# Kernel tuning notes

Measured on AMD Instinct MI355X. Metric: run time of the kernel, lower is better.

## Reference

```python
import math
import jax, jax.numpy as jnp
from jax import lax

D_MODEL = 1024
BATCH = 8
SEQ = 8192
DEPTH = 2

D_FF = 2816
N_EVEN = (DEPTH + 1) // 2
N_ODD = DEPTH // 2
S5_WIDTH = D_MODEL // 2
S5_GROUP = 16
S5_GROUPS = S5_WIDTH // S5_GROUP
S5_STATE = 64
GLA_HEADS = 4
GLA_DK = D_MODEL // 4 // GLA_HEADS
GLA_DV = D_MODEL // 2 // GLA_HEADS
GLA_RANK = 16
GLA_GATE_NORM = 16.0
RET_HEADS = 8
RET_DK = D_MODEL // RET_HEADS
RET_DV = 2 * D_MODEL // RET_HEADS
ROPE_BASE = 10000.0
CHUNK = 64
EPS = 1e-6

AB_IN = S5_WIDTH + 2 * GLA_HEADS * GLA_DK + 2 * GLA_HEADS * GLA_DV + 2 * GLA_RANK
AB_OUT = S5_WIDTH + GLA_HEADS * GLA_DV
RET_IN = 2 * RET_HEADS * RET_DK + 2 * RET_HEADS * RET_DV
RET_OUT = RET_HEADS * RET_DV


def rmsnorm(x, g):
    xf = x.astype(jnp.float32)
    y = xf * lax.rsqrt(jnp.mean(xf * xf, axis=-1, keepdims=True) + EPS)
    return (y * g.astype(jnp.float32)).astype(x.dtype)


def head_rmsnorm(o, g):
    y = o * lax.rsqrt(jnp.mean(o * o, axis=-1, keepdims=True) + EPS)
    return y * g.astype(jnp.float32).reshape(o.shape[-2], o.shape[-1])


def swiglu_ffn(h, w1, w2):
    gate, up = jnp.split(h @ w1, 2, axis=-1)
    return (jax.nn.silu(gate) * up) @ w2


def to_heads(t, n_heads):
    b, l, _ = t.shape
    return t.reshape(b, l, n_heads, -1).transpose(0, 2, 1, 3)


def flip_seq(t):
    return jnp.flip(t, axis=2)


def _complex_affine_combine(e1, e2):
    a1r, a1i, b1r, b1i = e1
    a2r, a2i, b2r, b2i = e2
    return (a2r * a1r - a2i * a1i,
            a2r * a1i + a2i * a1r,
            a2r * b1r - a2i * b1i + b2r,
            a2r * b1i + a2i * b1r + b2i)


def s5_bidirectional(u, lam_re, lam_im, b_re, b_im, c_re, c_im, log_dt, d_skip):
    f32 = jnp.float32
    uf = u.astype(f32)
    seq_len = u.shape[1]
    y = uf * d_skip.astype(f32).reshape(S5_GROUPS, S5_GROUP)
    for direction in range(2):
        lr = jnp.minimum(lam_re[direction].astype(f32), -1e-4)
        li = lam_im[direction].astype(f32)
        dt = jnp.exp(log_dt[direction].astype(f32))[:, None]
        mag = jnp.exp(lr * dt)
        ar = mag * jnp.cos(li * dt)
        ai = mag * jnp.sin(li * dt)
        den = lr * lr + li * li
        cr = ((ar - 1.0) * lr + ai * li) / den
        ci = (ai * lr - (ar - 1.0) * li) / den
        br = b_re[direction].astype(f32)
        bi = b_im[direction].astype(f32)
        bbr = cr[..., None] * br - ci[..., None] * bi
        bbi = cr[..., None] * bi + ci[..., None] * br
        bu_r = jnp.einsum('blgp,gnp->blgn', uf, bbr)
        bu_i = jnp.einsum('blgp,gnp->blgn', uf, bbi)
        a_r = jnp.broadcast_to(ar[None, None], (1, seq_len) + ar.shape)
        a_i = jnp.broadcast_to(ai[None, None], (1, seq_len) + ai.shape)
        _, _, xr, xi = lax.associative_scan(_complex_affine_combine, (a_r, a_i, bu_r, bu_i),
                                            reverse=(direction == 1), axis=1)
        y = y + jnp.einsum('blgn,gpn->blgp', xr, c_re[direction].astype(f32)) \
              - jnp.einsum('blgn,gpn->blgp', xi, c_im[direction].astype(f32))
    return y


def gla_chunked(q, k, v, g, strict):
    b_, h_, l_, dk = q.shape
    dv = v.shape[-1]
    n = l_ // CHUNK
    q = q.reshape(b_, h_, n, CHUNK, dk)
    k = k.reshape(b_, h_, n, CHUNK, dk)
    v = v.reshape(b_, h_, n, CHUNK, dv)
    g = g.reshape(b_, h_, n, CHUNK, dk)
    cum = jnp.cumsum(g, axis=3)
    q_dec = q * jnp.exp(cum)
    k_inv = k * jnp.exp(-cum)
    mask = jnp.tril(jnp.ones((CHUNK, CHUNK), dtype=bool), k=-1 if strict else 0)
    scores = jnp.where(mask, jnp.einsum('bhnid,bhnjd->bhnij', q_dec, k_inv), 0.0)
    o_intra = jnp.einsum('bhnij,bhnjv->bhniv', scores, v)
    last = cum[:, :, :, -1:, :]
    kv = jnp.einsum('bhnjd,bhnjv->bhndv', k * jnp.exp(last - cum), v)
    chunk_decay = jnp.exp(last[:, :, :, 0, :])

    def step(state, inp):
        dec, kv_c = inp
        return dec[..., None] * state + kv_c, state

    _, s_before = lax.scan(step, jnp.zeros((b_, h_, dk, dv), jnp.float32),
                           (jnp.moveaxis(chunk_decay, 2, 0), jnp.moveaxis(kv, 2, 0)))
    s_before = jnp.moveaxis(s_before, 0, 2)
    o_inter = jnp.einsum('bhnid,bhndv->bhniv', q_dec, s_before)
    return (o_intra + o_inter).reshape(b_, h_, l_, dv)


def retention_chunkwise(q, k, v, log_gamma, strict):
    b_, h_, l_, dk = q.shape
    dv = v.shape[-1]
    n = l_ // CHUNK
    q = q.reshape(b_, h_, n, CHUNK, dk)
    k = k.reshape(b_, h_, n, CHUNK, dk)
    v = v.reshape(b_, h_, n, CHUNK, dv)
    idx_i = jnp.arange(CHUNK)
    diff_i = idx_i[:, None] - idx_i[None, :]
    mask = diff_i >= (1 if strict else 0)
    idx = idx_i.astype(jnp.float32)
    diff = jnp.maximum(diff_i, 0).astype(jnp.float32)
    decay_mat = jnp.where(mask[None], jnp.exp(diff[None] * log_gamma[:, None, None]), 0.0)
    scores = jnp.einsum('bhnid,bhnjd->bhnij', q, k) * decay_mat[None, :, None]
    o_intra = jnp.einsum('bhnij,bhnjv->bhniv', scores, v)
    zeta = jnp.exp((CHUNK - 1.0 - idx)[None, :] * log_gamma[:, None])
    xi = jnp.exp((idx + 1.0)[None, :] * log_gamma[:, None])
    kv = jnp.einsum('bhnjd,bhnjv,hj->bhndv', k, v, zeta)
    chunk_decay = jnp.exp(CHUNK * log_gamma)

    def step(state, kv_c):
        return chunk_decay[None, :, None, None] * state + kv_c, state

    _, r_before = lax.scan(step, jnp.zeros((b_, h_, dk, dv), jnp.float32), jnp.moveaxis(kv, 2, 0))
    r_before = jnp.moveaxis(r_before, 0, 2)
    o_inter = jnp.einsum('bhnid,bhndv,hi->bhniv', q, r_before, xi)
    return (o_intra + o_inter).reshape(b_, h_, l_, dv)


def rotary(t):
    dk = t.shape[-1]
    half = dk // 2
    pos = jnp.arange(t.shape[2], dtype=jnp.float32)
    inv = jnp.exp(-math.log(ROPE_BASE) * jnp.arange(half, dtype=jnp.float32) / half)
    ang = pos[:, None] * inv[None, :]
    cos, sin = jnp.cos(ang), jnp.sin(ang)
    t1, t2 = t[..., :half], t[..., half:]
    return jnp.concatenate([t1 * cos - t2 * sin, t1 * sin + t2 * cos], axis=-1)


def s5_gla_mixer(h, w_in, lam_re, lam_im, b_re, b_im, c_re, c_im, log_dt, d_skip, w_glu,
                 w_gk, b_gk, gla_norm, w_out):
    b_, l_, _ = h.shape
    hk = GLA_HEADS * GLA_DK
    hv = GLA_HEADS * GLA_DV
    proj = h @ w_in
    cuts = [S5_WIDTH, S5_WIDTH + hk, S5_WIDTH + 2 * hk, S5_WIDTH + 2 * hk + hv, S5_WIDTH + 2 * hk + 2 * hv]
    u, q, k, v, og, glo = jnp.split(proj, cuts, axis=-1)
    y = s5_bidirectional(u.reshape(b_, l_, S5_GROUPS, S5_GROUP), lam_re, lam_im, b_re, b_im,
                         c_re, c_im, log_dt, d_skip).reshape(b_, l_, S5_WIDTH)
    gy = jax.nn.gelu(y).astype(h.dtype)
    s5_out = gy * jax.nn.sigmoid(gy @ w_glu)
    glo = glo.reshape(b_, l_, 2, GLA_RANK)
    gk = jnp.einsum('blsr,srk->blsk', glo, w_gk) + b_gk
    gk = jax.nn.log_sigmoid(gk.astype(jnp.float32)) / GLA_GATE_NORM
    qh = to_heads(q, GLA_HEADS).astype(jnp.float32) * GLA_DK ** -0.5
    kh = to_heads(k, GLA_HEADS).astype(jnp.float32)
    vh = to_heads(v, GLA_HEADS).astype(jnp.float32)
    gf = to_heads(gk[:, :, 0], GLA_HEADS)
    gb = to_heads(gk[:, :, 1], GLA_HEADS)
    o_f = gla_chunked(qh, kh, vh, gf, strict=False)
    o_b = flip_seq(gla_chunked(flip_seq(qh), flip_seq(kh), flip_seq(vh), flip_seq(gb), strict=True))
    o = head_rmsnorm((o_f + o_b).transpose(0, 2, 1, 3), gla_norm).reshape(b_, l_, hv)
    gla_out = o.astype(h.dtype) * jax.nn.silu(og)
    return jnp.concatenate([s5_out, gla_out], axis=-1) @ w_out


def retention_mixer(h, w_in, ret_norm, w_out):
    b_, l_, _ = h.shape
    hk = RET_HEADS * RET_DK
    hv = RET_HEADS * RET_DV
    q, k, v, og = jnp.split(h @ w_in, [hk, 2 * hk, 2 * hk + hv], axis=-1)
    qh = rotary(to_heads(q, RET_HEADS).astype(jnp.float32))
    kh = rotary(to_heads(k, RET_HEADS).astype(jnp.float32)) * RET_DK ** -0.5
    vh = to_heads(v, RET_HEADS).astype(jnp.float32)
    lg_f = jnp.log1p(-jnp.exp2(-5.0 - jnp.arange(RET_HEADS, dtype=jnp.float32)))
    lg_b = lg_f[::-1]
    o_f = retention_chunkwise(qh, kh, vh, lg_f, strict=False)
    o_b = flip_seq(retention_chunkwise(flip_seq(qh), flip_seq(kh), flip_seq(vh), lg_b, strict=True))
    o = head_rmsnorm((o_f + o_b).transpose(0, 2, 1, 3), ret_norm).reshape(b_, l_, hv)
    return (o.astype(h.dtype) * jax.nn.silu(og)) @ w_out


def setup_inputs(seed: int = 0) -> dict:
    key = jax.random.key(seed)
    ks = jax.random.split(key, 32)
    f32 = jnp.float32

    def nrm(k, shape, scale):
        return jax.random.normal(k, shape, f32) * scale

    def gain(k, shape):
        return 1.0 + 0.02 * jax.random.normal(k, shape, f32)

    n_idx = jnp.arange(S5_STATE, dtype=f32)
    return {
        'x': nrm(ks[0], (BATCH, SEQ, D_MODEL), 1.0),
        'ffn1_norm': gain(ks[1], (DEPTH, D_MODEL)),
        'ffn1_w1': nrm(ks[2], (DEPTH, D_MODEL, 2 * D_FF), D_MODEL ** -0.5),
        'ffn1_w2': nrm(ks[3], (DEPTH, D_FF, D_MODEL), D_FF ** -0.5),
        'mix_norm': gain(ks[4], (DEPTH, D_MODEL)),
        'ffn2_norm': gain(ks[5], (DEPTH, D_MODEL)),
        'ffn2_w1': nrm(ks[6], (DEPTH, D_MODEL, 2 * D_FF), D_MODEL ** -0.5),
        'ffn2_w2': nrm(ks[7], (DEPTH, D_FF, D_MODEL), D_FF ** -0.5),
        'ab_w_in': nrm(ks[8], (N_EVEN, D_MODEL, AB_IN), D_MODEL ** -0.5),
        's5_lambda_re': -0.5 + 0.01 * jax.random.normal(ks[9], (N_EVEN, 2, S5_GROUPS, S5_STATE), f32),
        's5_lambda_im': math.pi * n_idx + 0.01 * jax.random.normal(ks[10], (N_EVEN, 2, S5_GROUPS, S5_STATE), f32),
        's5_b_re': nrm(ks[11], (N_EVEN, 2, S5_GROUPS, S5_STATE, S5_GROUP), (2 * S5_GROUP) ** -0.5),
        's5_b_im': nrm(ks[12], (N_EVEN, 2, S5_GROUPS, S5_STATE, S5_GROUP), (2 * S5_GROUP) ** -0.5),
        's5_c_re': nrm(ks[13], (N_EVEN, 2, S5_GROUPS, S5_GROUP, S5_STATE), (2 * S5_STATE) ** -0.5),
        's5_c_im': nrm(ks[14], (N_EVEN, 2, S5_GROUPS, S5_GROUP, S5_STATE), (2 * S5_STATE) ** -0.5),
        's5_log_dt': jax.random.uniform(ks[15], (N_EVEN, 2, S5_GROUPS), f32, math.log(1e-3), math.log(1e-1)),
        's5_d': nrm(ks[16], (N_EVEN, S5_WIDTH), 1.0),
        's5_w_glu': nrm(ks[17], (N_EVEN, S5_WIDTH, S5_WIDTH), S5_WIDTH ** -0.5),
        'gla_w_gk': nrm(ks[18], (N_EVEN, 2, GLA_RANK, GLA_HEADS * GLA_DK), GLA_RANK ** -0.5),
        'gla_b_gk': nrm(ks[19], (N_EVEN, 2, GLA_HEADS * GLA_DK), 0.1),
        'gla_norm': gain(ks[20], (N_EVEN, GLA_HEADS * GLA_DV)),
        'ab_w_out': nrm(ks[21], (N_EVEN, AB_OUT, D_MODEL), AB_OUT ** -0.5),
        'ret_w_in': nrm(ks[22], (N_ODD, D_MODEL, RET_IN), D_MODEL ** -0.5),
        'ret_norm': gain(ks[23], (N_ODD, RET_OUT)),
# ... rest of the reference not shown
```

## Files before the change

### kernel.hip

```cpp
#include <hip/hip_runtime.h>
#include <hip/hip_cooperative_groups.h>
#include <cstdio>
#include <cstdint>
namespace cg = cooperative_groups;

#ifndef ONE_LAUNCH
#define ONE_LAUNCH 1
#endif

#ifndef PHASE_MASK
#define PHASE_MASK 0xffffffffffull
#endif
#define EN(n) (((PHASE_MASK) >> (n)) & 1ull)
#ifndef PROBE_MASK
#define PROBE_MASK 0ull
#endif
#define LAS __attribute__((address_space(3)))
typedef unsigned short bf16_t;
typedef short bf16x8 __attribute__((ext_vector_type(8)));
typedef float f32x4 __attribute__((ext_vector_type(4)));
typedef float f32x2 __attribute__((ext_vector_type(2)));
typedef unsigned u32x2 __attribute__((ext_vector_type(2)));
typedef unsigned u32x4 __attribute__((ext_vector_type(4)));
__device__ __forceinline__ u32x4 mk4(unsigned a, unsigned b, unsigned c, unsigned d) { return (u32x4){a, b, c, d}; }
// ... 200 lines not shown
            for (int m = 0; m < 4; ++m) { const size_t ro = (size_t)(row0 + ai * 128 + m * 16) * 1024 + col0; float sq = 0.f;
#pragma unroll
                for (int bj = 0; bj < 2; ++bj) { const size_t o = ro + bj * 128; const f32x4 x0 = *(const f32x4*)(Xin + o), x1 = *(const f32x4*)(Xin + o + 4);
                    const f32x4 y0 = x0 + alpha * acc[ai][bj][m][0], y1 = x1 + alpha * acc[ai][bj][m][1]; *(f32x4*)(X + o) = y0; *(f32x4*)(X + o + 4) = y1;
                    if (STATS) { uint4 w; w.x = pack2(y0[0], y0[1]); w.y = pack2(y0[2], y0[3]); w.z = pack2(y1[0], y1[1]); w.w = pack2(y1[2], y1[3]); *(uint4*)(XB + o) = w;
                        sq += y0[0] * y0[0] + y0[1] * y0[1] + y0[2] * y0[2] + y0[3] * y0[3] + y1[0] * y1[0] + y1[1] * y1[1] + y1[2] * y1[2] + y1[3] * y1[3]; } }
                if (STATS) { sq += __shfl_xor(sq, 16); sq += __shfl_xor(sq, 32); if (fq == 0) SS[(size_t)(row0 + ai * 128 + m * 16) * 16 + u.pn * 4 + wc] = sq; } }
    }
};
struct EpiBf16 {
    static constexpr bool PERM = true, RSTD = true;
    bf16_t* O; int ldc; const float* SS;
    __device__ __forceinline__ void operator()(AccRef acc, const Unit& u, int wr, int wc, int fr, int fq, const LAS float* rsl) const {
        const int row0 = u.pm * 256 + wr * 64 + fr, col0 = u.pn * 256 + wc * 32 + 8 * fq;
#pragma unroll
        for (int ai = 0; ai < 2; ++ai)
#pragma unroll
            for (int m = 0; m < 4; ++m) { bf16_t* rowp = O + (size_t)(row0 + ai * 128 + m * 16) * ldc + col0; const float rs = rsl[ai * 128 + wr * 64 + m * 16 + fr];
#pragma unroll
                for (int bj = 0; bj < 2; ++bj) { const f32x4 v0 = rs * acc[ai][bj][m][0], v1 = rs * acc[ai][bj][m][1]; uint4 w; w.x = pack2(v0[0], v0[1]); w.y = pack2(v0[2], v0[3]); w.z = pack2(v1[0], v1[1]); w.w = pack2(v1[2], v1[3]);
                    *(uint4*)(rowp + bj * 128) = w; } }
    }
};
struct EpiWin0 {
    static constexpr bool PERM = true, RSTD = true;
    bf16_t* AS5; bf16_t* PQ; const float* SS;
    __device__ __forceinline__ void operator()(AccRef acc, const Unit& u, int wr, int wc, int fr, int fq, const LAS float* rsl) const {
        const int row0 = u.pm * 256 + wr * 64 + fr, col0 = u.pn * 256 + wc * 32 + 8 * fq;
#pragma unroll
        for (int ai = 0; ai < 2; ++ai)
#pragma unroll
            for (int m = 0; m < 4; ++m) { const int r = row0 + ai * 128 + m * 16; const float rs = rsl[ai * 128 + wr * 64 + m * 16 + fr];
#pragma unroll
                for (int bj = 0; bj < 2; ++bj) { const int c = col0 + bj * 128; const f32x4 v0 = rs * acc[ai][bj][m][0], v1 = rs * acc[ai][bj][m][1];
                    uint4 w; w.x = pack2(v0[0], v0[1]); w.y = pack2(v0[2], v0[3]); w.z = pack2(v1[0], v1[1]); w.w = pack2(v1[2], v1[3]);
                    if (u.pn < 2) *(uint4*)(AS5 + ((size_t)((c >> 4) * 1024 + (r >> 6))) * 1280 + (r & 63) * 16 + (c & 15)) = w;
                    else *(uint4*)(PQ + (size_t)r * 1792 + (c - 512)) = w; } }
    }
};
struct EpiGLU {
    static constexpr bool PERM = true, RSTD = false;
    const bf16_t* GY; bf16_t* MIX;
    __device__ __forceinline__ void operator()(AccRef acc, const Unit& u, int wr, int wc, int fr, int fq, const LAS float* rsl) const {
        const int row0 = u.pm * 256 + wr * 64 + fr, col0 = u.pn * 256 + wc * 32 + 8 * fq;
#pragma unroll
        for (int ai = 0; ai < 2; ++ai)
// ... 25 lines not shown
struct EpiS5Y {
    static constexpr bool PERM = true, RSTD = false;
    bf16_t* GY;
    __device__ __forceinline__ void operator()(AccRef acc, const Unit& u, int wr, int wc, int fr, int fq, const LAS float* rsl) const {
        const int row0 = u.pm * 256 + wr * 64 + fr, col0 = u.pn * 256 + wc * 32 + 8 * fq;
#pragma unroll
        for (int ai = 0; ai < 2; ++ai)
#pragma unroll
            for (int m = 0; m < 4; ++m) { const int bc = row0 + ai * 128 + m * 16;
#pragma unroll
                for (int bj = 0; bj < 2; ++bj) { const int c = col0 + bj * 128; const f32x4 v0 = acc[ai][bj][m][0], v1 = acc[ai][bj][m][1]; uint4 w;
                    w.x = pack2(gelu_tanh(v0[0]), gelu_tanh(v0[1])); w.y = pack2(gelu_tanh(v0[2]), gelu_tanh(v0[3])); w.z = pack2(gelu_tanh(v1[0]), gelu_tanh(v1[1])); w.w = pack2(gelu_tanh(v1[2]), gelu_tanh(v1[3]));
                    *(uint4*)(GY + ((size_t)bc * 64 + (c >> 4)) * 512 + u.bz * 16 + (c & 15)) = w; } }
    }
};

__device__ void transpose_job(const float* __restrict__ src, int K, int Nsrc, bf16_t* __restrict__ dst, int Ndst, int mode, LAS float* tile, int b0, int nb, const float* __restrict__ gain) {
    const int tid = otid();
    const int ntk = K >> 8, nt = (Ndst >> 6) * ntk;
    for (int t = obid() - b0; t < nt; t += nb) {
        const int tn = t / ntk, tk = t % ntk, n0 = tn * 64, k0 = tk * 256;
        int ns0 = n0;
        if (mode == 1) { const int tt = n0 >> 8, j = n0 & 255; ns0 = (j < 128) ? (tt * 128 + j) : (2816 + tt * 128 + (j - 128)); }
        const int r = tid >> 4, c4 = (tid & 15) * 4;
        float4 v[8];
#pragma unroll
        for (int rr = 0; rr < 8; ++rr) { v[rr] = make_float4(0.f, 0.f, 0.f, 0.f);
            if (ns0 + c4 + 3 < Nsrc) v[rr] = *(const float4*)(src + (size_t)(k0 + r + rr * 32) * Nsrc + ns0 + c4);
            if (gain) { const float gk = gain[k0 + r + rr * 32]; v[rr].x *= gk; v[rr].y *= gk; v[rr].z *= gk; v[rr].w *= gk; } }
#pragma unroll
        for (int rr = 0; rr < 8; ++rr) { const int kk = r + rr * 32; LAS float* tp = tile + (kk >> 6) * (64 * 65) + (kk & 63) * 65 + c4;
            tp[0] = v[rr].x; tp[1] = v[rr].y; tp[2] = v[rr].z; tp[3] = v[rr].w; }
        __syncthreads();
        const int n = tid >> 3, kq = (tid & 7) * 8;
#pragma unroll
        for (int kt = 0; kt < 4; ++kt) { const LAS float* tp = tile + kt * (64 * 65); uint4 w;
            w.x = pack2(tp[(kq + 0) * 65 + n], tp[(kq + 1) * 65 + n]); w.y = pack2(tp[(kq + 2) * 65 + n], tp[(kq + 3) * 65 + n]);
            w.z = pack2(tp[(kq + 4) * 65 + n], tp[(kq + 5) * 65 + n]); w.w = pack2(tp[(kq + 6) * 65 + n], tp[(kq + 7) * 65 + n]);
            *(uint4*)(dst + (size_t)(n0 + n) * K + k0 + kt * 64 + kq) = w; }
        __syncthreads();
    }
}

__device__ void s5_pre(CP P, int g, int dir, int part, LAS unsigned char* lds) {
    LAS f32x2* pw = (LAS f32x2*)lds;
    LAS f32x2* Bb = pw + 65 * 64;
    LAS f32x2* Cc = Bb + 64 * 16;
    const int tid = otid();
    float* Ktab = (float*)(P->ws + OFF_KTAB); float* AT = (float*)(P->ws + OFF_S5P);
    bf16_t* KG = (bf16_t*)(P->ws + OFF_KG); bf16_t* H = (bf16_t*)(P->ws + OFF_H);
    if (tid < 64) { const int n = tid, gi = (dir * 32 + g) * 64 + n;
        const double lr = fmin((double)P->in[9][gi], -1e-4), li = (double)P->in[10][gi], dt = (double)expf(P->in[15][dir * 32 + g]);
        const double em1 = (double)expm1f((float)(lr * dt)), mag = 1.0 + em1;
        double rev = li * dt * 0.15915494309189535; rev -= rint(rev); const float th = (float)(rev * 6.283185307179586), thh = 0.5f * th;
// ... 33 lines not shown
}

template <bool FINAL> __device__ void phase_norm(const float* __restrict__ x, const float* __restrict__ g, bf16_t* __restrict__ xb, float* __restrict__ ss_out, float* __restrict__ outf, int b0, int nb, int rbeg, int rend);
__device__ void phase_prologue(CP P, LAS unsigned char* lds) {
    const int tid = otid(), bq = obid();
    if (bq < 128) { if (EN(20)) s5_pre(P, bq >> 2, (bq >> 1) & 1, bq & 1, lds);
        phase_norm<false>(P->in[0], nullptr, (bf16_t*)(P->ws + OFF_XN), (float*)(P->ws + OFF_SSQ), nullptr, 0, 128, 0, 40960); return; }
    const int b0 = 128, nb = (int)gridDim.x - 128;
    if (EN(21)) { float* cs = (float*)(P->ws + OFF_ROPE); float* sn = cs + 8192 * 64;
        for (int idx = (bq - b0) * NTHR + tid; idx < 8192 * 64; idx += nb * NTHR) { const int pos = idx >> 6, f = idx & 63;
            const float inv = expf(-9.210340371976184f * (float)f * (1.0f / 64.0f)); const float ang = (float)pos * inv;
            cs[idx] = cosf(ang); sn[idx] = sinf(ang); } }
    phase_norm<false>(P->in[0], nullptr, (bf16_t*)(P->ws + OFF_XN), (float*)(P->ws + OFF_SSQ), nullptr, b0, nb, 40960, 65536);
    LAS float* tile = (LAS float*)lds;
    if (EN(22)) for (int l = 0; l < 2; ++l) {
        transpose_job(P->in[2] + (size_t)l * 1024 * 5632, 1024, 5632, (bf16_t*)(P->ws + OFF_W1 + (size_t)(2 * l) * SZ_W1), 5632, 1, tile, b0, nb, P->in[1] + l * 1024);
        transpose_job(P->in[6] + (size_t)l * 1024 * 5632, 1024, 5632, (bf16_t*)(P->ws + OFF_W1 + (size_t)(2 * l + 1) * SZ_W1), 5632, 1, tile, b0, nb, P->in[5] + l * 1024);
        transpose_job(P->in[3] + (size_t)l * 2816 * 1024, 2816, 1024, (bf16_t*)(P->ws + OFF_W2 + (size_t)(2 * l) * SZ_W2), 1024, 0, tile, b0, nb, nullptr);
        transpose_job(P->in[7] + (size_t)l * 2816 * 1024, 2816, 1024, (bf16_t*)(P->ws + OFF_W2 + (size_t)(2 * l + 1) * SZ_W2), 1024, 0, tile, b0, nb, nullptr);
    }
    if (EN(22)) transpose_job(P->in[8], 1024, 2080, (bf16_t*)(P->ws + OFF_WIN0), 2304, 0, tile, b0, nb, P->in[4]);
    if (EN(22)) transpose_job(P->in[17], 512, 512, (bf16_t*)(P->ws + OFF_WGLU), 512, 0, tile, b0, nb, nullptr);
    if (EN(22)) transpose_job(P->in[21], 1024, 1024, (bf16_t*)(P->ws + OFF_WOUT0), 1024, 0, tile, b0, nb, nullptr);
    if (EN(22)) transpose_job(P->in[22], 1024, 6144, (bf16_t*)(P->ws + OFF_WIN1), 6144, 0, tile, b0, nb, P->in[4] + 1024);
    if (EN(22)) transpose_job(P->in[24], 2048, 1024, (bf16_t*)(P->ws + OFF_WOUT1), 1024, 0, tile, b0, nb, nullptr);
}

__device__ void phase_kmat(CP P) {
    const float* Ktab = (const float*)(P->ws + OFF_KTAB); bf16_t* KG = (bf16_t*)(P->ws + OFF_KG); const float* dsk = P->in[16];
    for (int idx = obid() * NTHR + otid(); idx < 32 * 1024 * 512; idx += gridDim.x * NTHR) {
        const int kp = idx & 511, row = (idx >> 9) & 1023, g = idx >> 19, t = row >> 4, p = row & 15, k = kp * 2, s = k >> 4, pp = k & 15;
        float v0 = 0.f, v1 = 0.f;
        if (s <= t) { const float* b = Ktab + ((size_t)((g * 2 + 0) * 64 + (t - s))) * 256 + p * 16 + pp; v0 += b[0]; v1 += b[1]; }
        if (s >= t) { const float* b = Ktab + ((size_t)((g * 2 + 1) * 64 + (s - t))) * 256 + p * 16 + pp; v0 += b[0]; v1 += b[1]; }
        if (s == t) { const float dv = dsk[g * 16 + p]; if (pp == p) v0 += dv; if (pp + 1 == p) v1 += dv; }
        *(unsigned*)(KG + ((size_t)(g * 1024 + row)) * 1280 + k) = pack2(v0, v1);
    }
}

template <bool FINAL>
__device__ void phase_norm(const float* __restrict__ x, const float* __restrict__ g, bf16_t* __restrict__ xb, float* __restrict__ ss_out, float* __restrict__ outf, int b0, int nb, int rbeg, int rend) {
    const int tid_ = otid(), lane = tid_ & 63, wid = tid_ >> 6; const int bq = obid() - b0;
    if (bq < 0) return;
    f32x4 gv[4];
#pragma unroll
    for (int i = 0; i < 4; ++i) gv[i] = FINAL ? *(const f32x4*)(g + (lane + 64 * i) * 4) : (f32x4){1.f, 1.f, 1.f, 1.f};
    for (int row0 = rbeg + bq * 8 + wid; row0 < rend; row0 += nb * 16) {
// ... 200 lines not shown
    lds_barrier();
    { LAS float* ost = G; float o[16]; float ss = 0.f;
#pragma unroll
        for (int i = 0; i < 4; ++i) { const f32x4 v = *(const LAS f32x4*)(ost + t * 132 + v16 + i * 4); o[4 * i] = v[0]; o[4 * i + 1] = v[1]; o[4 * i + 2] = v[2]; o[4 * i + 3] = v[3]; ss += v[0] * v[0] + v[1] * v[1] + v[2] * v[2] + v[3] * v[3]; }
        ss += __shfl_xor(ss, 1); ss += __shfl_xor(ss, 2); ss += __shfl_xor(ss, 4);
        const float rstd = rsqrtf(ss * (1.0f / 128.0f) + 1e-6f);
        const float* gn = P->in[20] + h * 128 + v16;
        bf16_t* op = MIX + (size_t)(m0 + t) * 1024 + 512 + h * 128 + v16;
#pragma unroll
        for (int hh = 0; hh < 2; ++hh) { const uint4 raw = hh ? ogr1 : ogr0; const unsigned rw[4] = {raw.x, raw.y, raw.z, raw.w}; unsigned ow[4];
#pragma unroll
            for (int i = 0; i < 4; ++i) { const int e = hh * 8 + 2 * i; const float g0 = bflo(rw[i]), g1 = bfhi(rw[i]);
                ow[i] = pack2(o[e] * rstd * gn[e] * silu_f(g0), o[e + 1] * rstd * gn[e + 1] * silu_f(g1)); }
            *(uint4*)(op + hh * 8) = make_uint4(ow[0], ow[1], ow[2], ow[3]); } }
    lds_barrier();
}

__device__ __forceinline__ float ret_lg(int h) {
    float v = -0.0317486983145803f;
    v = h == 1 ? -0.015748356968139168f : v; v = h == 2 ? -0.007843177461025893f : v; v = h == 3 ? -0.003913899321136329f : v; v = h == 4 ? -0.0019550348358033506f : v;
    v = h == 5 ? -0.0009770396478266127f : v; v = h == 6 ? -0.0004884004981088745f : v; v = h == 7 ? -0.0002441704321739145f : v; return v;
}

struct KRaw { uint4 a, b; f32x4 c0, c1, s0, s1; };
__device__ __forceinline__ KRaw rot_load(const bf16_t* rowp, const float* cs, const float* sn, int dq) {
    KRaw k; k.a = *(const uint4*)(rowp + dq); k.b = *(const uint4*)(rowp + 64 + dq);
    k.c0 = *(const f32x4*)(cs + dq); k.c1 = *(const f32x4*)(cs + dq + 4); k.s0 = *(const f32x4*)(sn + dq); k.s1 = *(const f32x4*)(sn + dq + 4); return k;
}
__device__ __forceinline__ void rot_apply(const KRaw& k, float (&r1)[8], float (&r2)[8]) {
    const unsigned aw[4] = {k.a.x, k.a.y, k.a.z, k.a.w}, bw[4] = {k.b.x, k.b.y, k.b.z, k.b.w};
#pragma unroll
    for (int i = 0; i < 8; ++i) { const float t1 = (i & 1) ? bfhi(aw[i >> 1]) : bflo(aw[i >> 1]), t2 = (i & 1) ? bfhi(bw[i >> 1]) : bflo(bw[i >> 1]);
        const float cv = i < 4 ? k.c0[i & 3] : k.c1[i & 3], sv = i < 4 ? k.s0[i & 3] : k.s1[i & 3]; r1[i] = t1 * cv - t2 * sv; r2[i] = t1 * sv + t2 * cv; }
}
__device__ __forceinline__ void load_rot(const bf16_t* rowp, const float* cs, const float* sn, int dq, float (&r1)[8], float (&r2)[8]) { const KRaw k = rot_load(rowp, cs, sn, dq); rot_apply(k, r1, r2); }

__device__ void ret_a_unit(CP P, int hf, int unit, LAS unsigned char* lds) {
    const int vh = (unit >> 3) & 1, ur = (unit & 7) | ((unit >> 4) << 3), sc = ur & 31, h = (ur >> 5) & 7, bl = ur >> 8;
    const bf16_t* PR = (const bf16_t*)(P->ws + OFF_PROJ1); bf16_t* RST = (bf16_t*)(P->ws + OFF_RST);
    const float* cs = (const float*)(P->ws + OFF_ROPE); const float* sn = cs + 8192 * 64;
    const int tid = otid(), lane = tid & 63, wid = tid >> 6;
    const size_t r0 = (size_t)bl * 8192 + sc * 256;
    const float lgf = ret_lg(h), lgb = ret_lg(7 - h);
    LAS bf16_t* kf = (LAS bf16_t*)lds;
    LAS bf16_t* kb = (LAS bf16_t*)(lds + 17408);
    LAS bf16_t* Vs = (LAS bf16_t*)(lds + 34816);
    f32x4 acc[4][4];
#pragma unroll
    for (int a = 0; a < 4; ++a)
#pragma unroll
        for (int n = 0; n < 4; ++n) acc[a][n] = (f32x4){0.f, 0.f, 0.f, 0.f};
    const int mb = (wid >> 1) * 4, nb = (wid & 1) * 4;
    const LAS bf16_t* kA = (mb >= 8) ? kb : kf; const int dt0 = (mb & 7) * 16;
    const int pj = tid >> 3, pdq = (tid & 7) * 8, pv16 = (tid & 7) * 16;
    const bf16_t* kbase = PR + (r0 + pj) * 6144 + 1024 + h * 128; const bf16_t* vbase = PR + (r0 + pj) * 6144 + 2048 + h * 256 + vh * 128 + pv16;
    KRaw kr = rot_load(kbase, cs + (sc * 256 + pj) * 64, sn + (sc * 256 + pj) * 64, pdq);
    uint4 vr0 = *(const uint4*)(vbase), vr1 = *(const uint4*)(vbase + 8);
    for (int jb = 0; jb < 4; ++jb) {
        { const int j = pj, dq = pdq, J = jb * 64 + j; float r1[8], r2[8];
            rot_apply(kr, r1, r2);
            const float sf = 0.08838834764831845f * __expf((float)(255 - J) * lgf), sb = 0.08838834764831845f * __expf((float)J * lgb);
            *(LAS u32x4*)(kf + j * 136 + dq) = mk4(pack2(r1[0] * sf, r1[1] * sf), pack2(r1[2] * sf, r1[3] * sf), pack2(r1[4] * sf, r1[5] * sf), pack2(r1[6] * sf, r1[7] * sf));
            *(LAS u32x4*)(kf + j * 136 + 64 + dq) = mk4(pack2(r2[0] * sf, r2[1] * sf), pack2(r2[2] * sf, r2[3] * sf), pack2(r2[4] * sf, r2[5] * sf), pack2(r2[6] * sf, r2[7] * sf));
            *(LAS u32x4*)(kb + j * 136 + dq) = mk4(pack2(r1[0] * sb, r1[1] * sb), pack2(r1[2] * sb, r1[3] * sb), pack2(r1[4] * sb, r1[5] * sb), pack2(r1[6] * sb, r1[7] * sb));
            *(LAS u32x4*)(kb + j * 136 + 64 + dq) = mk4(pack2(r2[0] * sb, r2[1] * sb), pack2(r2[2] * sb, r2[3] * sb), pack2(r2[4] * sb, r2[5] * sb), pack2(r2[6] * sb, r2[7] * sb));
            *(LAS u32x4*)(Vs + j * 136 + pv16) = mk4(vr0.x, vr0.y, vr0.z, vr0.w); *(LAS u32x4*)(Vs + j * 136 + pv16 + 8) = mk4(vr1.x, vr1.y, vr1.z, vr1.w); }
        lds_barrier();
        if (jb < 3) { const int J = (jb + 1) * 64 + pj; kr = rot_load(kbase + (size_t)(jb + 1) * 64 * 6144, cs + (sc * 256 + J) * 64, sn + (sc * 256 + J) * 64, pdq);
            vr0 = *(const uint4*)(vbase + (size_t)(jb + 1) * 64 * 6144); vr1 = *(const uint4*)(vbase + (size_t)(jb + 1) * 64 * 6144 + 8); }
#pragma unroll
        for (int ks = 0; ks < 2; ++ks) { bf16x8 af[4], bfr[4];
#pragma unroll
            for (int a = 0; a < 4; ++a) af[a] = frag_tr(kA + ks * 32 * 136 + dt0 + a * 16, 136, lane);
#pragma unroll
            for (int n = 0; n < 4; ++n) bfr[n] = frag_tr(Vs + ks * 32 * 136 + (nb + n) * 16, 136, lane);
#pragma unroll
            for (int a = 0; a < 4; ++a)
#pragma unroll
                for (int n = 0; n < 4; ++n) acc[a][n] = __builtin_amdgcn_mfma_f32_16x16x32_bf16(bfr[n], af[a], acc[a][n], 0, 0, 0); }
        lds_barrier();
    }
#pragma unroll
    for (int a = 0; a < 4; ++a) { const int row = (mb + a) * 16 + (lane & 15), dir = row >> 7, d = row & 127;
        bf16_t* out = RST + ((size_t)(((bl * 8 + h) * 2 + dir) * 32 + sc)) * 32768 + d * 256 + vh * 128 + 4 * (lane >> 4);
// ... 8 lines not shown
        const float dec = __expf(256.0f * ret_lg(dir == 0 ? h : 7 - h));
        f32x4 S0 = (f32x4){0.f, 0.f, 0.f, 0.f}, S1 = S0;
#pragma unroll 8
        for (int cc = 0; cc < 32; ++cc) { const int c = dir == 0 ? cc : 31 - cc; bf16_t* p = RST + ((size_t)(bhd * 32 + c)) * 32768 + e;
            const uint4 t = *(const uint4*)p; uint4 o; o.x = pack2(S0[0], S0[1]); o.y = pack2(S0[2], S0[3]); o.z = pack2(S1[0], S1[1]); o.w = pack2(S1[2], S1[3]); *(uint4*)p = o;
            S0 = dec * S0 + (f32x4){bflo(t.x), bfhi(t.x), bflo(t.y), bfhi(t.y)}; S1 = dec * S1 + (f32x4){bflo(t.z), bfhi(t.z), bflo(t.w), bfhi(t.w)}; }
    }
}

__device__ void ret_c_unit(CP P, int hf, int unit, LAS unsigned char* lds) {
    const int rh = (unit >> 3) & 1, ur = (unit & 7) | ((unit >> 4) << 3), sc = ur & 31, h = (ur >> 5) & 7, bl = ur >> 8;
    const bf16_t* PR = (const bf16_t*)(P->ws + OFF_PROJ1); const bf16_t* RST = (const bf16_t*)(P->ws + OFF_RST);
    const float* cs = (const float*)(P->ws + OFF_ROPE); const float* sn = cs + 8192 * 64;
    const int tid = otid(), lane = tid & 63, wid = tid >> 6;
    const size_t r0 = (size_t)bl * 8192 + sc * 256;
    const float lgf = ret_lg(h), lgb = ret_lg(7 - h);
    LAS bf16_t* qs = (LAS bf16_t*)lds;
    LAS bf16_t* ks = (LAS bf16_t*)(lds + 34816);
    LAS bf16_t* Ps = (LAS bf16_t*)(lds + 52224);
    LAS bf16_t* Vs = (LAS bf16_t*)(lds + 70656);
    LAS float* red = (LAS float*)(lds + 104448);
    LAS bf16_t* qx = ks;
#pragma unroll
    for (int rep = 0; rep < 2; ++rep) { const int i = (tid >> 3) + rep * 64, dq = (tid & 7) * 8, I = rh * 128 + i, pos = sc * 256 + I; float r1[8], r2[8];
        load_rot(PR + (r0 + I) * 6144 + h * 128, cs + pos * 64, sn + pos * 64, dq, r1, r2);
        *(LAS u32x4*)(qs + i * 136 + dq) = mk4(pack2(r1[0], r1[1]), pack2(r1[2], r1[3]), pack2(r1[4], r1[5]), pack2(r1[6], r1[7]));
        *(LAS u32x4*)(qs + i * 136 + 64 + dq) = mk4(pack2(r2[0], r2[1]), pack2(r2[2], r2[3]), pack2(r2[4], r2[5]), pack2(r2[6], r2[7])); }
    f32x4 acc[2][8];
#pragma unroll
    for (int r = 0; r < 2; ++r)
#pragma unroll
        for (int n = 0; n < 8; ++n) acc[r][n] = (f32x4){0.f, 0.f, 0.f, 0.f};
    const int mi2 = (wid & 3) * 2, nb = (wid >> 2) * 8;
    const int pj = tid >> 3, pdq = (tid & 7) * 8, pv32 = (tid & 7) * 32;
    const bf16_t* kbase = PR + (r0 + pj) * 6144 + 1024 + h * 128; const bf16_t* vbase = PR + (r0 + pj) * 6144 + 2048 + h * 256 + pv32;
    KRaw kr = rot_load(kbase, cs + (sc * 256 + pj) * 64, sn + (sc * 256 + pj) * 64, pdq);
    uint4 vr[4];
#pragma unroll
    for (int hh = 0; hh < 4; ++hh) vr[hh] = *(const uint4*)(vbase + hh * 8);
    uint4 st[4];
    const bf16_t* sbase = RST + ((size_t)((bl * 8 + h) * 2) * 32 + sc) * 32768;
    for (int kb = 0; kb < 4; ++kb) {
        { const int j = pj, dq = pdq; float r1[8], r2[8];
            rot_apply(kr, r1, r2);
            const float s = 0.08838834764831845f;
            *(LAS u32x4*)(ks + j * 136 + dq) = mk4(pack2(r1[0] * s, r1[1] * s), pack2(r1[2] * s, r1[3] * s), pack2(r1[4] * s, r1[5] * s), pack2(r1[6] * s, r1[7] * s));
            *(LAS u32x4*)(ks + j * 136 + 64 + dq) = mk4(pack2(r2[0] * s, r2[1] * s), pack2(r2[2] * s, r2[3] * s), pack2(r2[4] * s, r2[5] * s), pack2(r2[6] * s, r2[7] * s));
#pragma unroll
            for (int hh = 0; hh < 4; ++hh) *(LAS u32x4*)(Vs + j * 264 + pv32 + hh * 8) = mk4(vr[hh].x, vr[hh].y, vr[hh].z, vr[hh].w); }
        lds_barrier();
        if (kb < 3) { const int J = (kb + 1) * 64 + pj; kr = rot_load(kbase + (size_t)(kb + 1) * 64 * 6144, cs + (sc * 256 + J) * 64, sn + (sc * 256 + J) * 64, pdq);
#pragma unroll
            for (int hh = 0; hh < 4; ++hh) vr[hh] = *(const uint4*)(vbase + (size_t)(kb + 1) * 64 * 6144 + hh * 8); }
        else {
#pragma unroll
            for (int i = 0; i < 4; ++i) { const int idx = tid + i * NTHR, v8 = (idx & 31) * 8, dd = idx >> 5; st[i] = *(const uint4*)(sbase + dd * 256 + v8); } }
#pragma unroll
        for (int tr = 0; tr < 2; ++tr)
#pragma unroll
            for (int tc = 0; tc < 2; ++tc) { const int ti = mi2 + tr, tj = (wid >> 2) * 2 + tc; f32x4 s = (f32x4){0.f, 0.f, 0.f, 0.f};
                s = mma16(qs + ti * 16 * 136, 136, ks + tj * 16 * 136, 136, 128, s, lane);
                const int i = ti * 16 + (lane & 15), j0 = tj * 16 + 4 * (lane >> 4), I = rh * 128 + i; float pv[4];
#pragma unroll
                for (int jj = 0; jj < 4; ++jj) { const int df = I - (kb * 64 + j0 + jj); const float dm = df >= 0 ? __expf((float)df * lgf) : __expf((float)(-df) * lgb); pv[jj] = s[jj] * dm; }
                *(LAS u32x2*)(Ps + i * 72 + j0) = mk2(pack2(pv[0], pv[1]), pack2(pv[2], pv[3])); }
        lds_barrier();
#pragma unroll
        for (int k2 = 0; k2 < 2; ++k2) { bf16x8 af[2], bfr[8];
#pragma unroll
            for (int r = 0; r < 2; ++r) af[r] = *(const LAS bf16x8*)(Ps + ((mi2 + r) * 16 + (lane & 15)) * 72 + k2 * 32 + (lane >> 4) * 8);
// ... 91 lines not shown
            if (sub == 1) { if (EN(2)) { if (ffn == 0) phase_kmat(P);
                pg8::Gemm g{ffn == 1 ? XB2 : XN, (const bf16_t*)(ws + OFF_W1 + (size_t)ffn * SZ_W1), 1024, 1024, 1024, 256, 22, 1, 0, 0}; EpiSwiGLU e{ACT, ssin}; pg8::gemm_phase(lds, g, e); } }
            else { if (EN(3)) { pg8::Gemm g{ACT, (const bf16_t*)(ws + OFF_W2 + (size_t)ffn * SZ_W2), 2816, 2816, 2816, 256, 4, 1, 0, 0};
                float* ssout = SSQ + (size_t)(ffn == 0 ? 1 : ffn == 1 ? 3 : 4) * SSN;
                if (ffn == 3) { EpiResid<false> e{xin, X, nullptr, nullptr, 0.5f}; pg8::gemm_phase(lds, g, e); }
                else { EpiResid<true> e{xin, X, XN, ssout, 0.5f}; pg8::gemm_phase(lds, g, e); } } }
        }
        else if (ph == 5) { if (EN(4)) { pg8::Gemm g{XN, (const bf16_t*)(ws + OFF_WIN0), 1024, 1024, 1024, 256, 9, 1, 0, 0}; EpiWin0 e{(bf16_t*)(ws + OFF_AS5), (bf16_t*)(ws + OFF_PQ), SSQ + SSN}; pg8::gemm_phase(lds, g, e); } }
        else if (ph == 6) { if (EN(5)) {
            if (EN(16)) { pg8::Gemm g{(const bf16_t*)(ws + OFF_AS5), (const bf16_t*)(ws + OFF_H), 1280, 1024, 1024, 4, 1, 32, (size_t)1024 * 1280, (size_t)256 * 1024}; EpiS5E e{(float*)(ws + OFF_E)}; pg8::gemm_phase(lds, g, e); }
            __syncthreads();
            if (EN(17)) for (int u = obid(); u < 4096; u += gridDim.x) gla_a_unit(P, u, lds);
        } }
        else if (ph == 7) { if (EN(6)) { phase_s5_scan(P); phase_gla_b(P); } }
        else if (ph == 8) { if (EN(7)) {
            if (EN(18)) { pg8::Gemm g{(const bf16_t*)(ws + OFF_AS5), (const bf16_t*)(ws + OFF_KG), 1280, 1280, 1280, 4, 4, 32, (size_t)1024 * 1280, (size_t)1024 * 1280}; EpiS5Y e{(bf16_t*)(ws + OFF_GY)}; pg8::gemm_phase(lds, g, e); }
            __syncthreads();
            if (EN(19)) for (int u = obid(); u < 4096; u += gridDim.x) gla_c_unit(P, u, lds);
        } }
        else if (ph == 9) { if (EN(8)) { pg8::Gemm g{(const bf16_t*)(ws + OFF_GY), (const bf16_t*)(ws + OFF_WGLU), 512, 512, 512, 256, 2, 1, 0, 0}; EpiGLU e{(const bf16_t*)(ws + OFF_GY), XN}; pg8::gemm_phase(lds, g, e); } }
        else if (ph == 10) { if (EN(9)) { pg8::Gemm g{XN, (const bf16_t*)(ws + OFF_WOUT0), 1024, 1024, 1024, 256, 4, 1, 0, 0}; EpiResid<true> e{X, X, XB2, SSQ + 2 * SSN, 1.0f}; pg8::gemm_phase(lds, g, e); } }
        else if (ph >= 18 && ph <= 27) {
            const int hf = (ph - 18) / 5, s = (ph - 18) % 5;
            if (s == 0) { if (EN(10)) { pg8::Gemm g{XN + (size_t)hf * 32768 * 1024, (const bf16_t*)(ws + OFF_WIN1), 1024, 1024, 1024, 128, 24, 1, 0, 0}; EpiBf16 e{(bf16_t*)(ws + OFF_PROJ1), 6144, SSQ + 4 * SSN + (size_t)hf * 32768 * 16}; pg8::gemm_phase(lds, g, e); } }
            else if (s == 1) { if (EN(11)) for (int u = obid(); u < 2048; u += gridDim.x) ret_a_unit(P, hf, u, lds); }
            else if (s == 2) { if (EN(12)) phase_ret_b(P); }
            else if (s == 3) { if (EN(13)) for (int u = obid(); u < 2048; u += gridDim.x) ret_c_unit(P, hf, u, lds); }
            else { if (EN(14)) { pg8::Gemm g{(const bf16_t*)(ws + OFF_OBUF), (const bf16_t*)(ws + OFF_WOUT1), 2048, 2048, 2048, 128, 4, 1, 0, 0};
                float* Xh = X + (size_t)hf * 32768 * 1024; EpiResid<true> e{Xh, Xh, XN + (size_t)hf * 32768 * 1024, SSQ + 5 * SSN + (size_t)hf * 32768 * 16, 1.0f}; pg8::gemm_phase(lds, g, e); } }
        }
        else if (ph == 31) { if (EN(15)) phase_norm<true>(X, P->in[25], nullptr, nullptr, X, 0, (int)gridDim.x, 0, 65536); }
        if (rep + 1 < reps) __syncthreads();
        }
        if (ph + 1 < ph1) { if (ph == 0) cg::this_grid().sync();
            else { ++nbar; grid_barrier((unsigned*)(P->ws + OFF_BAR), nbar * gridDim.x); } }
    }
}

extern "C" void kernel_launch(void* const* d_in, const int* in_sizes, int n_in, void* d_out, int out_size, void* d_ws, size_t ws_size, hipStream_t stream) {
    static int inited = 0;
    if (!inited) { (void)hipFuncSetAttribute((const void*)mega, hipFuncAttributeMaxDynamicSharedMemorySize, LDS_BYTES); inited = 1; }
    Params p{};
    for (int i = 0; i < 26; ++i) p.in[i] = (const float*)d_in[i];
    p.out = (float*)d_out; p.ws = (unsigned char*)d_ws;
    if (ws_size < OFF_R + 770 * MiB) fprintf(stderr, "kernel_launch: workspace too small (%zu)\n", ws_size);
    const int grid = 256;
#if ONE_LAUNCH
// ... 9 lines not shown
```

Before: 8.345 ms.

## Fuse RoPE and key scaling into retention input-projection GEMM epilogue

The retention Q/K rotary embedding and the 1/sqrt(dk) key scale move into the epilogue of the retention input-projection GEMM. The weight transpose gets a new mode that permutes the Q/K columns so each lane's accumulator fragments hold matching rotary pairs. The downstream ret_a and ret_c units then read pre-rotated Q/K directly, with no cos/sin table loads or rotation arithmetic. This removes redundant RoPE work repeated across units, at the cost of extra cos/sin table loads in the GEMM epilogue.

```diff
diff --git a/kernel.hip b/kernel.hip
--- a/kernel.hip
+++ b/kernel.hip
@@ -246,6 +246,24 @@
                     *(uint4*)(rowp + bj * 128) = w; } }
     }
 };
+struct EpiRetIn {
+    static constexpr bool PERM = true, RSTD = true;
+    bf16_t* O; int ldc; const float* SS; const float* cs; const float* sn; int rowbase;
+    __device__ __forceinline__ void operator()(AccRef acc, const Unit& u, int wr, int wc, int fr, int fq, const LAS float* rsl) const {
+        const int row0 = u.pm * 256 + wr * 64 + fr, col0 = u.pn * 256 + wc * 32 + 8 * fq, f = 16 * wc + 4 * fq;
+#pragma unroll
+        for (int ai = 0; ai < 2; ++ai)
+#pragma unroll
+            for (int m = 0; m < 4; ++m) { const int r = row0 + ai * 128 + m * 16; bf16_t* rowp = O + (size_t)r * ldc + col0; const float rs = rsl[ai * 128 + wr * 64 + m * 16 + fr];
+                f32x4 c4 = (f32x4){1.f, 1.f, 1.f, 1.f}, s4 = (f32x4){0.f, 0.f, 0.f, 0.f};
+                if (u.pn < 8) { const int pos = (rowbase + r) & 8191; c4 = *(const f32x4*)(cs + pos * 64 + f); s4 = *(const f32x4*)(sn + pos * 64 + f);
+                    if (u.pn >= 4) { c4 *= 0.08838834764831845f; s4 *= 0.08838834764831845f; } }
+#pragma unroll
+                for (int bj = 0; bj < 2; ++bj) { const f32x4 t1 = rs * acc[ai][bj][m][0], t2 = rs * acc[ai][bj][m][1]; const f32x4 v0 = t1 * c4 - t2 * s4, v1 = t1 * s4 + t2 * c4;
+                    uint4 w; w.x = pack2(v0[0], v0[1]); w.y = pack2(v0[2], v0[3]); w.z = pack2(v1[0], v1[1]); w.w = pack2(v1[2], v1[3]);
+                    *(uint4*)(rowp + bj * 128) = w; } }
+    }
+};
 struct EpiWin0 {
     static constexpr bool PERM = true, RSTD = true;
     bf16_t* AS5; bf16_t* PQ; const float* SS;
@@ -317,14 +335,17 @@
         const int tn = t / ntk, tk = t % ntk, n0 = tn * 64, k0 = tk * 256;
         int ns0 = n0;
         if (mode == 1) { const int tt = n0 >> 8, j = n0 & 255; ns0 = (j < 128) ? (tt * 128 + j) : (2816 + tt * 128 + (j - 128)); }
-        const int r = tid >> 4, c4 = (tid & 15) * 4;
+        const int r = tid >> 4; int c4 = (tid & 15) * 4;
+        const int c4d = c4;
+        if (mode == 2 && n0 < 2048) { const int s_ = (n0 + c4) & 127;
+            c4 = ((n0 + c4) & ~127) + 64 * ((s_ >> 2) & 1) + 16 * (s_ >> 5) + 4 * ((s_ >> 3) & 3) - n0; }
         float4 v[8];
 #pragma unroll
         for (int rr = 0; rr < 8; ++rr) { v[rr] = make_float4(0.f, 0.f, 0.f, 0.f);
             if (ns0 + c4 + 3 < Nsrc) v[rr] = *(const float4*)(src + (size_t)(k0 + r + rr * 32) * Nsrc + ns0 + c4);
             if (gain) { const float gk = gain[k0 + r + rr * 32]; v[rr].x *= gk; v[rr].y *= gk; v[rr].z *= gk; v[rr].w *= gk; } }
 #pragma unroll
-        for (int rr = 0; rr < 8; ++rr) { const int kk = r + rr * 32; LAS float* tp = tile + (kk >> 6) * (64 * 65) + (kk & 63) * 65 + c4;
+        for (int rr = 0; rr < 8; ++rr) { const int kk = r + rr * 32; LAS float* tp = tile + (kk >> 6) * (64 * 65) + (kk & 63) * 65 + c4d;
             tp[0] = v[rr].x; tp[1] = v[rr].y; tp[2] = v[rr].z; tp[3] = v[rr].w; }
         __syncthreads();
         const int n = tid >> 3, kq = (tid & 7) * 8;
@@ -404,7 +425,7 @@
     if (EN(22)) transpose_job(P->in[8], 1024, 2080, (bf16_t*)(P->ws + OFF_WIN0), 2304, 0, tile, b0, nb, P->in[4]);
     if (EN(22)) transpose_job(P->in[17], 512, 512, (bf16_t*)(P->ws + OFF_WGLU), 512, 0, tile, b0, nb, nullptr);
     if (EN(22)) transpose_job(P->in[21], 1024, 1024, (bf16_t*)(P->ws + OFF_WOUT0), 1024, 0, tile, b0, nb, nullptr);
-    if (EN(22)) transpose_job(P->in[22], 1024, 6144, (bf16_t*)(P->ws + OFF_WIN1), 6144, 0, tile, b0, nb, P->in[4] + 1024);
+    if (EN(22)) transpose_job(P->in[22], 1024, 6144, (bf16_t*)(P->ws + OFF_WIN1), 6144, 2, tile, b0, nb, P->in[4] + 1024);
     if (EN(22)) transpose_job(P->in[24], 2048, 1024, (bf16_t*)(P->ws + OFF_WOUT1), 1024, 0, tile, b0, nb, nullptr);
 }
 
@@ -651,18 +672,13 @@
     v = h == 5 ? -0.0009770396478266127f : v; v = h == 6 ? -0.0004884004981088745f : v; v = h == 7 ? -0.0002441704321739145f : v; return v;
 }
 
-struct KRaw { uint4 a, b; f32x4 c0, c1, s0, s1; };
-__device__ __forceinline__ KRaw rot_load(const bf16_t* rowp, const float* cs, const float* sn, int dq) {
-    KRaw k; k.a = *(const uint4*)(rowp + dq); k.b = *(const uint4*)(rowp + 64 + dq);
-    k.c0 = *(const f32x4*)(cs + dq); k.c1 = *(const f32x4*)(cs + dq + 4); k.s0 = *(const f32x4*)(sn + dq); k.s1 = *(const f32x4*)(sn + dq + 4); return k;
-}
+struct KRaw { uint4 a, b; };
+__device__ __forceinline__ KRaw rot_load(const bf16_t* rowp, const float*, const float*, int dq) { KRaw k; k.a = *(const uint4*)(rowp + dq); k.b = *(const uint4*)(rowp + 64 + dq); return k; }
 __device__ __forceinline__ void rot_apply(const KRaw& k, float (&r1)[8], float (&r2)[8]) {
     const unsigned aw[4] = {k.a.x, k.a.y, k.a.z, k.a.w}, bw[4] = {k.b.x, k.b.y, k.b.z, k.b.w};
 #pragma unroll
-    for (int i = 0; i < 8; ++i) { const float t1 = (i & 1) ? bfhi(aw[i >> 1]) : bflo(aw[i >> 1]), t2 = (i & 1) ? bfhi(bw[i >> 1]) : bflo(bw[i >> 1]);
-        const float cv = i < 4 ? k.c0[i & 3] : k.c1[i & 3], sv = i < 4 ? k.s0[i & 3] : k.s1[i & 3]; r1[i] = t1 * cv - t2 * sv; r2[i] = t1 * sv + t2 * cv; }
-}
-__device__ __forceinline__ void load_rot(const bf16_t* rowp, const float* cs, const float* sn, int dq, float (&r1)[8], float (&r2)[8]) { const KRaw k = rot_load(rowp, cs, sn, dq); rot_apply(k, r1, r2); }
+    for (int i = 0; i < 8; ++i) { r1[i] = (i & 1) ? bfhi(aw[i >> 1]) : bflo(aw[i >> 1]); r2[i] = (i & 1) ? bfhi(bw[i >> 1]) : bflo(bw[i >> 1]); }
+}
 
 __device__ void ret_a_unit(CP P, int hf, int unit, LAS unsigned char* lds) {
     const int vh = (unit >> 3) & 1, ur = (unit & 7) | ((unit >> 4) << 3), sc = ur & 31, h = (ur >> 5) & 7, bl = ur >> 8;
@@ -688,7 +704,7 @@
     for (int jb = 0; jb < 4; ++jb) {
         { const int j = pj, dq = pdq, J = jb * 64 + j; float r1[8], r2[8];
             rot_apply(kr, r1, r2);
-            const float sf = 0.08838834764831845f * __expf((float)(255 - J) * lgf), sb = 0.08838834764831845f * __expf((float)J * lgb);
+            const float sf = __expf((float)(255 - J) * lgf), sb = __expf((float)J * lgb);
             *(LAS u32x4*)(kf + j * 136 + dq) = mk4(pack2(r1[0] * sf, r1[1] * sf), pack2(r1[2] * sf, r1[3] * sf), pack2(r1[4] * sf, r1[5] * sf), pack2(r1[6] * sf, r1[7] * sf));
             *(LAS u32x4*)(kf + j * 136 + 64 + dq) = mk4(pack2(r2[0] * sf, r2[1] * sf), pack2(r2[2] * sf, r2[3] * sf), pack2(r2[4] * sf, r2[5] * sf), pack2(r2[6] * sf, r2[7] * sf));
             *(LAS u32x4*)(kb + j * 136 + dq) = mk4(pack2(r1[0] * sb, r1[1] * sb), pack2(r1[2] * sb, r1[3] * sb), pack2(r1[4] * sb, r1[5] * sb), pack2(r1[6] * sb, r1[7] * sb));
@@ -743,10 +759,9 @@
     LAS float* red = (LAS float*)(lds + 104448);
     LAS bf16_t* qx = ks;
 #pragma unroll
-    for (int rep = 0; rep < 2; ++rep) { const int i = (tid >> 3) + rep * 64, dq = (tid & 7) * 8, I = rh * 128 + i, pos = sc * 256 + I; float r1[8], r2[8];
-        load_rot(PR + (r0 + I) * 6144 + h * 128, cs + pos * 64, sn + pos * 64, dq, r1, r2);
-        *(LAS u32x4*)(qs + i * 136 + dq) = mk4(pack2(r1[0], r1[1]), pack2(r1[2], r1[3]), pack2(r1[4], r1[5]), pack2(r1[6], r1[7]));
-        *(LAS u32x4*)(qs + i * 136 + 64 + dq) = mk4(pack2(r2[0], r2[1]), pack2(r2[2], r2[3]), pack2(r2[4], r2[5]), pack2(r2[6], r2[7])); }
+    for (int rep = 0; rep < 2; ++rep) { const int i = (tid >> 3) + rep * 64, dq = (tid & 7) * 8, I = rh * 128 + i;
+        const KRaw q_ = rot_load(PR + (r0 + I) * 6144 + h * 128, nullptr, nullptr, dq);
+        *(LAS u32x4*)(qs + i * 136 + dq) = mk4(q_.a.x, q_.a.y, q_.a.z, q_.a.w); *(LAS u32x4*)(qs + i * 136 + 64 + dq) = mk4(q_.b.x, q_.b.y, q_.b.z, q_.b.w); }
     f32x4 acc[2][8];
 #pragma unroll
     for (int r = 0; r < 2; ++r)
@@ -762,11 +777,8 @@
     uint4 st[4];
     const bf16_t* sbase = RST + ((size_t)((bl * 8 + h) * 2) * 32 + sc) * 32768;
     for (int kb = 0; kb < 4; ++kb) {
-        { const int j = pj, dq = pdq; float r1[8], r2[8];
-            rot_apply(kr, r1, r2);
-            const float s = 0.08838834764831845f;
-            *(LAS u32x4*)(ks + j * 136 + dq) = mk4(pack2(r1[0] * s, r1[1] * s), pack2(r1[2] * s, r1[3] * s), pack2(r1[4] * s, r1[5] * s), pack2(r1[6] * s, r1[7] * s));
-            *(LAS u32x4*)(ks + j * 136 + 64 + dq) = mk4(pack2(r2[0] * s, r2[1] * s), pack2(r2[2] * s, r2[3] * s), pack2(r2[4] * s, r2[5] * s), pack2(r2[6] * s, r2[7] * s));
+        { const int j = pj, dq = pdq;
+            *(LAS u32x4*)(ks + j * 136 + dq) = mk4(kr.a.x, kr.a.y, kr.a.z, kr.a.w); *(LAS u32x4*)(ks + j * 136 + 64 + dq) = mk4(kr.b.x, kr.b.y, kr.b.z, kr.b.w);
 #pragma unroll
             for (int hh = 0; hh < 4; ++hh) *(LAS u32x4*)(Vs + j * 264 + pv32 + hh * 8) = mk4(vr[hh].x, vr[hh].y, vr[hh].z, vr[hh].w); }
         lds_barrier();
@@ -904,7 +916,7 @@
         else if (ph == 10) { if (EN(9)) { pg8::Gemm g{XN, (const bf16_t*)(ws + OFF_WOUT0), 1024, 1024, 1024, 256, 4, 1, 0, 0}; EpiResid<true> e{X, X, XB2, SSQ + 2 * SSN, 1.0f}; pg8::gemm_phase(lds, g, e); } }
         else if (ph >= 18 && ph <= 27) {
             const int hf = (ph - 18) / 5, s = (ph - 18) % 5;
-            if (s == 0) { if (EN(10)) { pg8::Gemm g{XN + (size_t)hf * 32768 * 1024, (const bf16_t*)(ws + OFF_WIN1), 1024, 1024, 1024, 128, 24, 1, 0, 0}; EpiBf16 e{(bf16_t*)(ws + OFF_PROJ1), 6144, SSQ + 4 * SSN + (size_t)hf * 32768 * 16}; pg8::gemm_phase(lds, g, e); } }
+            if (s == 0) { if (EN(10)) { pg8::Gemm g{XN + (size_t)hf * 32768 * 1024, (const bf16_t*)(ws + OFF_WIN1), 1024, 1024, 1024, 128, 24, 1, 0, 0}; EpiRetIn e{(bf16_t*)(ws + OFF_PROJ1), 6144, SSQ + 4 * SSN + (size_t)hf * 32768 * 16, (const float*)(ws + OFF_ROPE), (const float*)(ws + OFF_ROPE) + 8192 * 64, hf * 32768}; pg8::gemm_phase(lds, g, e); } }
             else if (s == 1) { if (EN(11)) for (int u = obid(); u < 2048; u += gridDim.x) ret_a_unit(P, hf, u, lds); }
             else if (s == 2) { if (EN(12)) phase_ret_b(P); }
             else if (s == 3) { if (EN(13)) for (int u = obid(); u < 2048; u += gridDim.x) ret_c_unit(P, hf, u, lds); }
```

Measured after the change: 8.328 ms. About the same (-0.2%).
